# Kernel optimization log

Measured on AMD Instinct MI355X. Metric: run time of the kernel, lower is better.

The kernel has to match this reference:

```python
import functools
import jax, jax.numpy as jnp
from jax import lax
import numpy as np

D_MODEL = 1024
BATCH = 32
SEQ = 256
DEPTH = 2
DEC_BATCH = 2
DEC_SEQ = 1024
PAST_LEN = 256

GRID_W = 64
DH = 64
H_A = 8
KV_A = 2
H_B = 8
H_C = 8
H_D = 8
KV_D = 2
D_MIX_EVEN = (H_A + H_B) * DH
D_MIX_ODD = (H_C + H_D) * DH
D_FF = 2816
ADA_CHUNKS = 9
QBLOCK = 128
MLSTM_CHUNK = 64
NA_KH = 8
NA_KW = 16
NA_SLAB = 2 * NA_KW
SWA_WIN = 128
ROPE_THETA = 10000.0
ROPE_FREQS = DH // 4
ATTN_SCALE = DH ** -0.5
NEG_INF = -1e30
EPS = 1e-6
EVEN_SIZES = (H_A * DH, KV_A * DH, KV_A * DH, H_B * DH, H_B * DH, H_B * DH, 4 * H_B, H_B * DH)
ODD_SIZES = (H_C * DH, H_C * DH, H_C * DH, H_D * DH, KV_D * DH, KV_D * DH)


def rms_norm(x, g):
    xf = x.astype(jnp.float32)
    y = xf * lax.rsqrt(jnp.mean(xf * xf, axis=-1, keepdims=True) + EPS)
    return (y * g.astype(jnp.float32)).astype(x.dtype)


def modulate(h, shift, scale):
    return h * (1 + scale) + shift


def adaln(cond, w, b):
    m = jax.nn.silu(cond) @ w + b
    m = m.reshape(-1, 1, ADA_CHUNKS, D_MODEL)
    return [m[:, :, i] for i in range(ADA_CHUNKS)]


def swiglu(h, w_in, w_out):
    g, u = jnp.split(h @ w_in, 2, axis=-1)
    return (jax.nn.silu(g) * u) @ w_out


def split_cols(p, sizes):
    return jnp.split(p, np.cumsum(sizes)[:-1].tolist(), axis=-1)


def axial_rope(L, dtype):
    t = jnp.arange(L)
    pos = jnp.stack([t // GRID_W, t % GRID_W], axis=-1).astype(jnp.float32)
    freqs = ROPE_THETA ** (-jnp.arange(ROPE_FREQS, dtype=jnp.float32) / ROPE_FREQS)
    ang = (pos[:, :, None] * freqs).reshape(L, 2 * ROPE_FREQS)
    return jnp.cos(ang)[:, None, :].astype(dtype), jnp.sin(ang)[:, None, :].astype(dtype)


def apply_rope(x, cos, sin):
    x1, x2 = jnp.split(x, 2, axis=-1)
    return jnp.concatenate([x1 * cos - x2 * sin, x2 * cos + x1 * sin], axis=-1)


def attend_dense(q, k, v, sink=None):
    B, L, H, dh = q.shape
    KV = k.shape[2]
    G = H // KV
    nb = L // QBLOCK
    qb = q.reshape(B, nb, QBLOCK, KV, G, dh).swapaxes(0, 1)

    def block(qblk):
        s = jnp.einsum('bqkgd,bskd->bkgqs', qblk, k).astype(jnp.float32) * ATTN_SCALE
        if sink is None:
            p = jax.nn.softmax(s, axis=-1)
        else:
            sk = jnp.broadcast_to(sink.astype(jnp.float32).reshape(KV, G, 1, 1), s.shape[:-1] + (1,))
            p = jax.nn.softmax(jnp.concatenate([sk, s], axis=-1), axis=-1)[..., 1:]
        return jnp.einsum('bkgqs,bskd->bqkgd', p.astype(v.dtype), v)

    o = lax.map(block, qb)
    return o.swapaxes(0, 1).reshape(B, L, H * dh)


def swa_latent(q, k, v, k_ctx, v_ctx, sink):
    B, L, H, dh = q.shape
    KV = k.shape[2]
    G = H // KV
    nb = L // QBLOCK
    span = QBLOCK + 2 * SWA_WIN
    pad = ((0, 0), (SWA_WIN, SWA_WIN), (0, 0), (0, 0))
    kidx = jnp.arange(nb)[:, None] * QBLOCK + jnp.arange(span)[None, :]
    kb = jnp.pad(k, pad)[:, kidx]
    vb = jnp.pad(v, pad)[:, kidx]
    qb = q.reshape(B, nb, QBLOCK, KV, G, dh)
    s_loc = jnp.einsum('bnqkgd,bnskd->bnkgqs', qb, kb).astype(jnp.float32) * ATTN_SCALE
    qpos = jnp.arange(L).reshape(nb, QBLOCK)
    kpos = kidx - SWA_WIN
    ok = ((kpos[:, None, :] >= 0) & (kpos[:, None, :] < L)
          & (jnp.abs(kpos[:, None, :] - qpos[:, :, None]) <= SWA_WIN))
    s_loc = jnp.where(ok[None, :, None, None], s_loc, NEG_INF)
    s_ctx = jnp.einsum('bnqkgd,bskd->bnkgqs', qb, k_ctx).astype(jnp.float32) * ATTN_SCALE
    sk = jnp.broadcast_to(sink.astype(jnp.float32).reshape(1, 1, KV, G, 1, 1), s_ctx.shape[:-1] + (1,))
    p = jax.nn.softmax(jnp.concatenate([sk, s_ctx, s_loc], axis=-1), axis=-1).astype(v.dtype)
    P = k_ctx.shape[1]
    o = (jnp.einsum('bnkgqs,bskd->bnqkgd', p[..., 1:1 + P], v_ctx)
         + jnp.einsum('bnkgqs,bnskd->bnqkgd', p[..., 1 + P:], vb))
    return o.reshape(B, L, H * dh)


def na_latent(q, k, v, k_ctx, v_ctx, rpb):
    B, L, H, dh = q.shape
    rows = L // GRID_W
    kh = min(NA_KH, rows)
    ncb = GRID_W // NA_KW
    r = jnp.arange(rows)
    row_idx = jnp.clip(r - kh // 2, 0, rows - kh)[:, None] + jnp.arange(kh)[None, :]
    qcol = jnp.arange(GRID_W).reshape(ncb, NA_KW)
    col_idx = (jnp.clip(jnp.arange(ncb) * NA_KW - NA_KW // 2, 0, GRID_W - NA_SLAB)[:, None]
               + jnp.arange(NA_SLAB)[None, :])
    win_start = jnp.clip(qcol - NA_KW // 2, 0, GRID_W - NA_KW)
    col_ok = ((col_idx[:, None, :] >= win_start[..., None])
              & (col_idx[:, None, :] < win_start[..., None] + NA_KW))
    mask = jnp.broadcast_to(col_ok[:, :, None, :], (ncb, NA_KW, kh, NA_SLAB)).reshape(ncb, NA_KW, kh * NA_SLAB)
    gi = row_idx[:, None, :, None]
    gj = col_idx[None, :, None, :]
    kg = k.reshape(B, rows, GRID_W, H, dh)[:, gi, gj].reshape(B, rows, ncb, kh * NA_SLAB, H, dh)
    vg = v.reshape(B, rows, GRID_W, H, dh)[:, gi, gj].reshape(B, rows, ncb, kh * NA_SLAB, H, dh)
    qg = q.reshape(B, rows, ncb, NA_KW, H, dh)
    s_win = jnp.einsum('brnqhd,brnshd->brnhqs', qg, kg).astype(jnp.float32) * ATTN_SCALE
    dy = row_idx - r[:, None] + (NA_KH - 1)
    dx = jnp.clip(col_idx[:, None, :] - qcol[..., None] + (NA_KW - 1), 0, 2 * NA_KW - 2)
    bias = rpb.astype(jnp.float32)[:, dy[:, None, None, :, None], dx[None, :, :, None, :]]
    bias = bias.transpose(1, 2, 0, 3, 4, 5).reshape(rows, ncb, H, NA_KW, kh * NA_SLAB)
    s_win = jnp.where(mask[None, None, :, None], s_win + bias[None], NEG_INF)
    s_ctx = jnp.einsum('brnqhd,bshd->brnhqs', qg, k_ctx).astype(jnp.float32) * ATTN_SCALE
    p = jax.nn.softmax(jnp.concatenate([s_ctx, s_win], axis=-1), axis=-1).astype(v.dtype)
    P = k_ctx.shape[1]
    o = (jnp.einsum('brnhqs,bshd->brnqhd', p[..., :P], v_ctx)
         + jnp.einsum('brnhqs,brnshd->brnqhd', p[..., P:], vg))
    return o.reshape(B, L, H * dh)


def mlstm_scan(q, k, v, i_pre, f_pre, C0, n0, m0):
    B, L, H, dh = q.shape
    nc = L // MLSTM_CHUNK
    f32 = jnp.float32

    def chunks(a):
        return a.astype(f32).reshape((B, nc, MLSTM_CHUNK) + a.shape[2:]).swapaxes(0, 1)

    xs = (chunks(q), chunks(k) * (dh ** -0.5), chunks(v), chunks(i_pre),
          chunks(jax.nn.log_sigmoid(f_pre.astype(f32))))
    tri = jnp.tril(jnp.ones((MLSTM_CHUNK, MLSTM_CHUNK), dtype=bool))

    def step(carry, xc):
        C, n, m = carry
        qc, kc, vc, li, lf = xc
        li = li.swapaxes(1, 2)
        b = jnp.cumsum(lf.swapaxes(1, 2), axis=-1)
        d = jnp.where(tri, b[..., :, None] - b[..., None, :] + li[..., None, :], -jnp.inf)
        inter = b + m[..., None]
        mt = jnp.maximum(inter, d.max(axis=-1))
        w = jnp.exp(d - mt[..., None]) * jnp.einsum('bthd,bshd->bhts', qc, kc)
        w_inter = jnp.exp(inter - mt)
        num = (jnp.einsum('bhts,bshd->bhtd', w, vc)
               + w_inter[..., None] * jnp.einsum('bthk,bhkv->bhtv', qc, C))
        den = w.sum(axis=-1) + w_inter * jnp.einsum('bthk,bhk->bht', qc, n)
        h = num / jnp.maximum(jnp.abs(den), jnp.exp(-mt))[..., None]
        b_last = b[..., -1]
        dec = b_last[..., None] - b + li
        m_new = jnp.maximum(b_last + m, dec.max(axis=-1))
        ws = jnp.exp(dec - m_new[..., None])
        wc = jnp.exp(b_last + m - m_new)
        C_new = wc[..., None, None] * C + jnp.einsum('bhs,bshk,bshv->bhkv', ws, kc, vc)
        n_new = wc[..., None] * n + jnp.einsum('bhs,bshk->bhk', ws, kc)
        return (C_new, n_new, m_new), h.swapaxes(1, 2)

    (C, n, m), hs = lax.scan(step, (C0.astype(f32), n0.astype(f32), m0.astype(f32)), xs)
    return hs.swapaxes(0, 1).reshape(B, L, H, dh), C, n, m


def mlstm_bidir(qb, kb, vb, gates, ob, head_g, C0, n0, m0):
    B, L = qb.shape[:2]
    flip = lambda a: a[:, ::-1]
    hf, Cf, nf, mf = mlstm_scan(qb, kb, vb, gates[:, :, 0], gates[:, :, 1], C0[:, 0], n0[:, 0], m0[:, 0])
    hb, Cb, nb_, mb = mlstm_scan(flip(qb), flip(kb), flip(vb), flip(gates[:, :, 2]), flip(gates[:, :, 3]),
                                 C0[:, 1], n0[:, 1], m0[:, 1])
    h = (hf + flip(hb)).astype(qb.dtype)
    y = jax.nn.sigmoid(ob) * rms_norm(h, head_g.reshape(H_B, DH)).reshape(B, L, H_B * DH)
    return y, jnp.stack([Cf, Cb], axis=1), jnp.stack([nf, nb_], axis=1), jnp.stack([mf, mb], axis=1)


def even_project(h, w_in, qk_g, gate_b):
    B, L, _ = h.shape
    qa, ka, va, qb, kb, vb, gates, ob = split_cols(h @ w_in, EVEN_SIZES)
    qa = rms_norm(qa.reshape(B, L, H_A, DH), qk_g[0])
    ka = rms_norm(ka.reshape(B, L, KV_A, DH), qk_g[1])
    va = va.reshape(B, L, KV_A, DH)
    heads = lambda a: a.reshape(B, L, H_B, DH)
    gates = (gates + gate_b).reshape(B, L, 4, H_B)
    return qa, ka, va, heads(qb), heads(kb), heads(vb), gates, ob


def even_mixer_context(h, params):
    w_in, w_out, qk_g, gate_b, head_g = params
    B = h.shape[0]
    qa, ka, va, qb, kb, vb, gates, ob = even_project(h, w_in, qk_g, gate_b)
    ya = attend_dense(qa, ka, va)
    C0 = jnp.zeros((B, 2, H_B, DH, DH), jnp.float32)
    n0 = jnp.zeros((B, 2, H_B, DH), jnp.float32)
    m0 = jnp.zeros((B, 2, H_B), jnp.float32)
    yb, C, n, m = mlstm_bidir(qb, kb, vb, gates, ob, head_g, C0, n0, m0)
    return jnp.concatenate([ya, yb], axis=-1) @ w_out, (ka, va, C, n, m)


def even_mixer_latent(h, params, cache):
    w_in, w_out, qk_g, gate_b, head_g = params
    k_ctx, v_ctx, C0, n0, m0 = cache
    L = h.shape[1]
    qa, ka, va, qb, kb, vb, gates, ob = even_project(h, w_in, qk_g, gate_b)
    cos, sin = axial_rope(L, qa.dtype)
    qa, ka = apply_rope(qa, cos, sin), apply_rope(ka, cos, sin)
    ya = attend_dense(qa, jnp.concatenate([k_ctx.astype(ka.dtype), ka], axis=1),
                      jnp.concatenate([v_ctx.astype(va.dtype), va], axis=1))
    yb = mlstm_bidir(qb, kb, vb, gates, ob, head_g, C0, n0, m0)[0]
    return jnp.concatenate([ya, yb], axis=-1) @ w_out, ()

# ... rest of the reference not shown
```

## Files before the change

### kernel.hip

```cpp
#include <hip/hip_runtime.h>
#include <hip/hip_cooperative_groups.h>
#include <cstdio>
namespace cg = cooperative_groups;

#ifndef REP_MASK
#define REP_MASK 0
#endif
#ifndef SINGLE_LAUNCH
#define SINGLE_LAUNCH 1
#endif

typedef unsigned short u16;
typedef __attribute__((ext_vector_type(8))) short bf16x8;
typedef __attribute__((ext_vector_type(4))) float f32x4;
typedef __attribute__((ext_vector_type(4))) unsigned u32x4;
#define LAS __attribute__((address_space(3)))

constexpr int D = 1024, NCTX = 8192, MTOK = 10240;
constexpr int DFF = 2816, NFF = 5632;
constexpr int P0N = 2848, P0P = 3072, P1N = 2304;
constexpr int PSTR = 2944;
constexpr float EPS = 1e-6f;

enum { I_XP = 0, I_XS, I_C0K, I_C0V, I_SC, I_SN, I_SM, I_NAK, I_NAV, I_SWK, I_SWV, I_C, I_CCTX, I_NF,
       I_L0 = 14, I_L1 = 26 };
enum { L_ADAW = 0, L_ADAB, L_NORM, L_F1I, L_F1O, L_F2I, L_F2O, L_MI, L_MO, L_X0, L_X1, L_X2 };

constexpr size_t O_X = 0, O_K0 = 10485760, O_V0 = 11534336, O_C = 12582912, O_N = 14680064, O_M = 14712832,
                 O_KC1 = 14713344, O_VC1 = 18907648, O_KD1 = 23101952, O_VD1 = 24150528;

constexpr size_t SZ_WIN = (size_t)NFF * D * 2;
constexpr size_t SZ_WOUT = (size_t)D * DFF * 2;
constexpr size_t OFF_WIN = 0;
constexpr size_t OFF_WOUT = OFF_WIN + 4 * SZ_WIN;
constexpr size_t OFF_WMI0 = OFF_WOUT + 4 * SZ_WOUT;
constexpr size_t OFF_WMI1 = OFF_WMI0 + (size_t)P0P * D * 2;
constexpr size_t OFF_WMO = OFF_WMI1 + (size_t)P1N * D * 2;
constexpr size_t OFF_MOD = OFF_WMO + 2 * (size_t)D * D * 2;
constexpr size_t OFF_ROPE = OFF_MOD + 2 * 3 * 9216 * 4;
constexpr size_t OFF_CTR = OFF_ROPE + 2 * 1024 * 32 * 4;
constexpr size_t OFF_BAR = OFF_CTR + 256;
constexpr size_t OFF_ROWSS = OFF_CTR + 16384;
constexpr size_t OFF_BIAS = OFF_ROWSS + (size_t)7 * MTOK * 4;
constexpr size_t ZERO_BYTES = 16384 + (size_t)7 * MTOK * 4 + (size_t)2 * 3 * 3 * NFF * 4;
constexpr size_t OFF_XN = OFF_CTR + ZERO_BYTES;
constexpr size_t OFF_YMIX = OFF_XN + (size_t)MTOK * D * 2;
constexpr size_t OFF_HP = OFF_YMIX + (size_t)MTOK * D * 2;
constexpr size_t OFF_GATES = OFF_HP + (size_t)MTOK * PSTR * 2;
constexpr size_t OFF_STC = OFF_GATES + (size_t)MTOK * 32 * 4;
constexpr size_t OFF_STN = OFF_STC + (size_t)2560 * 4096 * 4;
constexpr size_t OFF_STM = OFF_STN + (size_t)2560 * 64 * 4;
constexpr size_t WS_TOTAL = OFF_STM + 2560 * 4;

constexpr int TS = 68;
constexpr int TILE_F = 64 * TS;
constexpr int SMEM_BYTES = 8 * TILE_F * 4 + 4096;
constexpr int NTH = 512;
constexpr int DYN_LDS = SMEM_BYTES + 32;

struct Params {
  const float* in[37];
  float* out;
  char* ws;
};
typedef const __attribute__((address_space(4))) Params* CP;

__device__ __forceinline__ int get_tid() { int t = threadIdx.x; asm volatile("" : "+v"(t)); return t; }
__device__ __forceinline__ u16 f2bf(float f) {
  unsigned u = __float_as_uint(f);
  u += 0x7fffu + ((u >> 16) & 1u);
  return (u16)(u >> 16);
}
__device__ __forceinline__ unsigned pack2(float a, float b) { return (unsigned)f2bf(a) | ((unsigned)f2bf(b) << 16); }
__device__ __forceinline__ float bflo(unsigned x) { return __uint_as_float(x << 16); }
__device__ __forceinline__ float bfhi(unsigned x) { return __uint_as_float(x & 0xffff0000u); }
__device__ __forceinline__ float grp16_sum(float v) {
  v += __shfl_xor(v, 1); v += __shfl_xor(v, 2); v += __shfl_xor(v, 4); v += __shfl_xor(v, 8); return v;
}
__device__ __forceinline__ float grp16_max(float v) {
  v = fmaxf(v, __shfl_xor(v, 1)); v = fmaxf(v, __shfl_xor(v, 2)); v = fmaxf(v, __shfl_xor(v, 4)); v = fmaxf(v, __shfl_xor(v, 8)); return v;
}
__device__ __forceinline__ float wave_sum(float v) {
  for (int o = 32; o; o >>= 1) v += __shfl_xor(v, o);
  return v;
}
__device__ __forceinline__ float wave_max(float v) {
  for (int o = 32; o; o >>= 1) v = fmaxf(v, __shfl_xor(v, o));
  return v;
}
__device__ __forceinline__ float wave_scan_add(float v, int lane) {
  for (int o = 1; o < 64; o <<= 1) { float t = __shfl_up(v, o); if (lane >= o) v += t; }
  return v;
}
__device__ __forceinline__ float wave_scan_max(float v, int lane) {
  for (int o = 1; o < 64; o <<= 1) { float t = __shfl_up(v, o); if (lane >= o) v = fmaxf(v, t); }
  return v;
}
__device__ __forceinline__ int cond_of(int row) { return row < NCTX ? 0 : 1 + ((row - NCTX) >> 10); }
__device__ __forceinline__ float sigmoidf_(float x) { return 1.f / (1.f + expf(-x)); }
__device__ __forceinline__ float logsigmoidf_(float x) { return fminf(x, 0.f) - log1pf(expf(-fabsf(x))); }

__device__ void conv_tile(const float* __restrict__ W, int K, int N, u16* __restrict__ Wt, int perm, int kt, int nt, float* T, int t, bool valid,
                          const float* shp, float* biasp) {
  {
    int r = t >> 4, c4 = t & 15;
    int c = c4 * 4;
    int src;
    if (perm == 1) src = ((nt & 3) < 2 ? 0 : DFF) + (nt >> 2) * 128 + (nt & 1) * 64 + c;
    else if (perm == 2) {
      int bj = (nt & 3) >> 1, wc = (nt & 1) * 2 + (c >> 5), w = c & 31;
      src = (nt >> 2) * 256 + wc * 64 + bj * 32 + w;
    } else src = nt * 64 + c;
    bool ok = valid && (src < N);
#pragma unroll
    for (int ps = 0; ps < 4; ++ps) {
      int k = r + ps * 16;
      float4 v = make_float4(0.f, 0.f, 0.f, 0.f);
      if (ok) v = *(const float4*)(W + (size_t)(kt * 64 + k) * N + src);
      float* tt = T + k * 65 + c;
      tt[0] = v.x; tt[1] = v.y; tt[2] = v.z; tt[3] = v.w;
    }
  }
  if (biasp && t < 192) T[4224 + t] = shp[(t >> 6) * 9216 + kt * 64 + (t & 63)];
  __syncthreads();
  if (valid && biasp && t < 192) {
    int a = t >> 6, c = t & 63;
    int src;
    if (perm == 1) src = ((nt & 3) < 2 ? 0 : DFF) + (nt >> 2) * 128 + (nt & 1) * 64 + c;
    else { int bj = (nt & 3) >> 1, wc = (nt & 1) * 2 + (c >> 5), w = c & 31; src = (nt >> 2) * 256 + wc * 64 + bj * 32 + w; }
    if (src < N) {
      const float* sh = T + 4224 + a * 64;
      float acc = 0.f;
#pragma unroll 16
      for (int k = 0; k < 64; ++k) acc += sh[k] * T[k * 65 + c];
      unsafeAtomicAdd(biasp + a * NFF + src, acc);
    }
  }
  if (valid) {
    int n = t >> 2, kp = t & 3;
    unsigned o[8];
#pragma unroll
// ... 154 lines not shown
    const float4* g = (const float4*)(p->in[I_L0 + L_NORM]);
    for (int row = blockIdx.x * 8 + w; row < MTOK; row += gridDim.x * 8) {
      const float4* src = (row < NCTX) ? (const float4*)(p->in[I_XP] + (size_t)row * D) : (const float4*)(p->in[I_XS] + (size_t)(row - NCTX) * D);
      float4* xr = (float4*)(x + (size_t)row * D);
      const float4* sc = (const float4*)(mod + (size_t)cond_of(row) * 9216 + 1024);
      float ss = 0.f;
#pragma unroll
      for (int i = 0; i < 4; ++i) {
        int q = lane + i * 64;
        float4 v = src[q];
        ss += v.x * v.x + v.y * v.y + v.z * v.z + v.w * v.w;
        xr[q] = v;
        float4 gg = g[q], s2 = sc[q];
        uint2 o = make_uint2(pack2(v.x * (gg.x * (1.f + s2.x)), v.y * (gg.y * (1.f + s2.y))), pack2(v.z * (gg.z * (1.f + s2.z)), v.w * (gg.w * (1.f + s2.w))));
        *(uint2*)(xn + (size_t)row * D + q * 4) = o;
      }
      ss = wave_sum(ss);
      if (lane == 0) rowss[row] = ss;
    }
  }
}

__device__ __forceinline__ void final_phase(CP p) {
  const int tid = get_tid(), lane = tid & 63, w = tid >> 6;
  float* x = p->out + O_X;
  const float* rowss = (const float*)(p->ws + OFF_ROWSS) + 6 * MTOK;
  const float4* g = (const float4*)p->in[I_NF];
  for (int row = blockIdx.x * 8 + w; row < MTOK; row += gridDim.x * 8) {
    float4* xr = (float4*)(x + (size_t)row * D);
    const float rstd = rsqrtf(rowss[row] * (1.f / 1024.f) + EPS);
#pragma unroll
    for (int i = 0; i < 4; ++i) {
      int q = lane + i * 64;
      float4 v = xr[q], gg = g[q];
      xr[q] = make_float4(v.x * rstd * gg.x, v.y * rstd * gg.y, v.z * rstd * gg.z, v.w * rstd * gg.w);
    }
  }
}

enum { EPI_SWIGLU = 0, EPI_RESID = 1, EPI_MIX0 = 2, EPI_MIX1 = 3 };
constexpr int BM = 256, BK = 64, HALF = 128, HT = HALF * BK, NXCD = 8, WGM = 8;

__device__ __forceinline__ int lds_byte(int r, int c) {
  int st = (r >> 4) * 2 + (c >> 5), rr = r & 15, cc = c & 31, ob = rr * 64 + cc * 2;
  return st * 1024 + (ob ^ (((ob >> 9) & 1) << 5));
}
__device__ __forceinline__ void stage_rc(int b, int& R, int& C) {
  int st = b / 1024, sb = b % 1024, swz = sb ^ (((sb >> 9) & 1) << 5);
  R = (st >> 1) * 16 + swz / 64; C = (st & 1) * 32 + (swz % 64) / 2;
}

template <int EPI>
__device__ __forceinline__ void gemm256_tile(CP p, const u16* A, const u16* Bt, const int K,
                                             const int brow, const int bcol, int l, int gchunk, float coef, int nid, u16* shm, const int tid0) {
#define SWZ_LANE() ([]() { unsigned ln = __builtin_amdgcn_mbcnt_hi(~0u, __builtin_amdgcn_mbcnt_lo(~0u, 0u)); asm volatile("" : "+v"(ln)); \
    unsigned ob = (ln & 15u) * 64u + (ln >> 4) * 16u; return ob ^ (((ob >> 9) & 1u) << 5); }())
#define SAI(b, h) ((b) * 2 + (h))
#define SBI(b, h) (4 + (b) * 2 + (h))
#define STAGE(PI, BASE, br, kt) do { \
    const char* _gb = (const char*)(BASE) + ((long)(br) * K + (long)(kt) * BK) * 2; \
    char* _lp = (char*)shm + (PI) * (HT * 2) + wave_lds; \
    __builtin_amdgcn_global_load_lds((const unsigned*)(_gb + voff0), (LAS unsigned*)(_lp), 16, 0, 0); \
    __builtin_amdgcn_global_load_lds((const unsigned*)(_gb + (long)K * 128 + voff0), (LAS unsigned*)(_lp + 8192), 16, 0, 0); } while (0)
#define LDA(dst, PI) do { unsigned _o = SWZ_LANE() + a_uni; asm volatile("" : "+v"(_o)); _o &= 0x23F0u; \
    _Pragma("unroll") for (int m = 0; m < 4; ++m) _Pragma("unroll") for (int k = 0; k < 2; ++k) \
      dst[m][k] = *reinterpret_cast<const bf16x8*>((const char*)shm + (PI) * (HT * 2) + m * 2048 + k * 1024 + _o); } while (0)
#define LDB(dst, PI) do { unsigned _o = SWZ_LANE() + b_uni; asm volatile("" : "+v"(_o)); _o &= 0x33F0u; \
    _Pragma("unroll") for (int n = 0; n < 2; ++n) _Pragma("unroll") for (int k = 0; k < 2; ++k) \
      dst[n][k] = *reinterpret_cast<const bf16x8*>((const char*)shm + (PI) * (HT * 2) + n * 2048 + k * 1024 + _o); } while (0)
#define MMA(ai, bj, At_, Bt_) do { __builtin_amdgcn_s_setprio(1); \
    _Pragma("unroll") for (int m = 0; m < 4; ++m) _Pragma("unroll") for (int n = 0; n < 2; ++n) _Pragma("unroll") for (int k = 0; k < 2; ++k) \
      acc[ai][bj][m][n] = __builtin_amdgcn_mfma_f32_16x16x32_bf16(At_[m][k], Bt_[n][k], acc[ai][bj][m][n], 0, 0, 0); \
    __builtin_amdgcn_s_setprio(0); } while (0)
#define WAIT_V(n) asm volatile("s_waitcnt vmcnt(" #n ")" ::: "memory")
#define WAIT_L(n) asm volatile("s_waitcnt lgkmcnt(" #n ")" ::: "memory")
#define BAR __builtin_amdgcn_s_barrier()
#define SCHED __builtin_amdgcn_sched_barrier(0)
  const int wid = __builtin_amdgcn_readfirstlane(tid0 >> 6), wr = wid >> 2, wc = wid & 3;
  const int wave_lds = (wid & 7) * 1024;
  unsigned voff0;
  { int r_, c_; stage_rc(tid0 * 16, r_, c_); voff0 = (unsigned)(r_ * K + c_) * 2u; }
  const unsigned a_uni = (unsigned)(wr * 8192), b_uni = (unsigned)(wc * 4096);
  f32x4 acc[2][2][4][2];
#pragma unroll
  for (int a = 0; a < 2; ++a)
#pragma unroll
    for (int b = 0; b < 2; ++b)
#pragma unroll
      for (int m = 0; m < 4; ++m)
#pragma unroll
        for (int n = 0; n < 2; ++n) acc[a][b][m][n] = (f32x4){0.f, 0.f, 0.f, 0.f};
  bf16x8 At[4][2], B0[2][2], B1[2][2];
  const int nt = K / BK;
  WAIT_V(0);
  __syncthreads();
  STAGE(SBI(0, 0), Bt, bcol, 0); STAGE(SAI(0, 0), A, brow, 0);
  STAGE(SBI(0, 1), Bt, bcol + HALF, 0); STAGE(SAI(0, 1), A, brow + HALF, 0);
  if (wr == 1) BAR;
  WAIT_V(4); BAR;
  STAGE(SBI(1, 0), Bt, bcol, 1); STAGE(SAI(1, 0), A, brow, 1); STAGE(SBI(1, 1), Bt, bcol + HALF, 1);
  WAIT_V(6); BAR;
  for (int t = 0; t < nt - 2; t += 2) {
    LDB(B0, SBI(0, 0)); SCHED; LDA(At, SAI(0, 0)); STAGE(SAI(1, 1), A, brow + HALF, t + 1);
    WAIT_L(8); BAR; WAIT_L(0); MMA(0, 0, At, B0); BAR; SCHED;
    LDB(B1, SBI(0, 1)); STAGE(SBI(0, 0), Bt, bcol, t + 2);
    BAR; WAIT_L(0); MMA(0, 1, At, B1); BAR;
    LDA(At, SAI(0, 1)); STAGE(SAI(0, 0), A, brow, t + 2);
    BAR; WAIT_L(0); MMA(1, 0, At, B0); BAR; SCHED;
    STAGE(SBI(0, 1), Bt, bcol + HALF, t + 2);
    WAIT_V(6); BAR; MMA(1, 1, At, B1); BAR;
    LDB(B0, SBI(1, 0)); SCHED; LDA(At, SAI(1, 0)); STAGE(SAI(0, 1), A, brow + HALF, t + 2);
    WAIT_L(8); BAR; WAIT_L(0); MMA(0, 0, At, B0); BAR; SCHED;
    LDB(B1, SBI(1, 1)); STAGE(SBI(1, 0), Bt, bcol, t + 3);
    BAR; WAIT_L(0); MMA(0, 1, At, B1); BAR;
    LDA(At, SAI(1, 1)); STAGE(SAI(1, 0), A, brow, t + 3);
    BAR; WAIT_L(0); MMA(1, 0, At, B0); BAR; SCHED;
    STAGE(SBI(1, 1), Bt, bcol + HALF, t + 3);
    WAIT_V(6); BAR; MMA(1, 1, At, B1); BAR;
  }
  { LDB(B0, SBI(0, 0)); LDA(At, SAI(0, 0)); STAGE(SAI(1, 1), A, brow + HALF, nt - 1);
    BAR; WAIT_L(0); MMA(0, 0, At, B0); BAR;
    LDB(B1, SBI(0, 1)); BAR; WAIT_L(0); MMA(0, 1, At, B1); BAR;
    LDA(At, SAI(0, 1)); WAIT_V(4); BAR; WAIT_L(0); MMA(1, 0, At, B0); MMA(1, 1, At, B1); BAR; }
  { LDB(B0, SBI(1, 0)); LDA(At, SAI(1, 0)); WAIT_V(2); BAR; WAIT_L(0); MMA(0, 0, At, B0); BAR;
    LDB(B1, SBI(1, 1)); WAIT_V(0); BAR; WAIT_L(0); MMA(0, 1, At, B1); BAR;
    LDA(At, SAI(1, 1)); BAR; WAIT_L(0); MMA(1, 0, At, B0); MMA(1, 1, At, B1); BAR; }
  if (wr == 0) BAR;
#undef SAI
#undef SWZ_LANE
#undef SBI
#undef STAGE
#undef LDA
#undef LDB
#undef MMA
#undef WAIT_V
#undef WAIT_L
#undef BAR
#undef SCHED
  unsigned lane_e = __builtin_amdgcn_mbcnt_hi(~0u, __builtin_amdgcn_mbcnt_lo(~0u, 0u));
  asm volatile("" : "+v"(lane_e));
  const int lane = (int)lane_e, fr = lane & 15, fq = lane >> 4, tid = wid * 64 + lane;
  if (EPI == EPI_SWIGLU) {
    u16* H = (u16*)(p->ws + OFF_HP);
    const int hcl = wc * 32 + fr;
    const int hc0 = (bcol >> 1) + hcl;
    const float* rowss = (const float*)(p->ws + OFF_ROWSS) + (size_t)nid * MTOK;
    const float* bias = (const float*)(p->ws + OFF_BIAS) + (size_t)(nid * 3 + cond_of(brow)) * NFF;
    float bg[2], bu[2];
#pragma unroll
    for (int n = 0; n < 2; ++n) { bg[n] = bias[hc0 + n * 16]; bu[n] = bias[DFF + hc0 + n * 16]; }
    u16* Hs = shm;
#pragma unroll
    for (int ai = 0; ai < 2; ++ai)
#pragma unroll
      for (int m = 0; m < 4; ++m)
#pragma unroll
        for (int j = 0; j < 4; ++j) {
          const int rl = ai * 128 + wr * 64 + m * 16 + fq * 4 + j;
          const float rstd = rsqrtf(rowss[brow + rl] * (1.f / 1024.f) + EPS);
#pragma unroll
          for (int n = 0; n < 2; ++n) {
            float g = acc[ai][0][m][n][j] * rstd + bg[n], u = acc[ai][1][m][n][j] * rstd + bu[n];
            float h = g / (1.f + __expf(-g)) * u;
            Hs[rl * 136 + hcl + n * 16] = f2bf(h);
          }
        }
    __syncthreads();
#pragma unroll
    for (int i = 0; i < 8; ++i) {
      const int q = tid + 512 * i, r = q >> 4, c = q & 15;
      const u32x4 v = *(const u32x4*)(Hs + r * 136 + c * 8);
      *(u32x4*)(H + (size_t)(brow + r) * DFF + (bcol >> 1) + c * 8) = v;
    }
  } else if (EPI == EPI_RESID) {
    float* x = p->out + O_X;
    const float* mod = (const float*)(p->ws + OFF_MOD);
    u16* xn = (u16*)(p->ws + OFF_XN);
    float* rowss = (float*)(p->ws + OFF_ROWSS) + (size_t)nid * MTOK;
    const int cnd = cond_of(brow);
    const bool has_next = nid < 6;
    const int ln = (nid % 6) / 3, wn = nid % 3;
    const int col4 = bcol + lane * 4;
    float4 gt4 = *(const float4*)(mod + (l * 3 + cnd) * 9216 + gchunk * 1024 + col4);
    gt4.x *= coef; gt4.y *= coef; gt4.z *= coef; gt4.w *= coef;
    float4 gs4 = make_float4(0.f, 0.f, 0.f, 0.f);
    if (has_next) {
      const float4 ng = *(const float4*)(p->in[(ln ? I_L1 : I_L0) + L_NORM] + wn * 1024 + col4);
      const float4 sc = *(const float4*)(mod + (ln * 3 + cnd) * 9216 + (3 * wn + 1) * 1024 + col4);
      gs4 = make_float4(ng.x * (1.f + sc.x), ng.y * (1.f + sc.y), ng.z * (1.f + sc.z), ng.w * (1.f + sc.w));
    }
    float* Cs = (float*)shm;
    float4 xv0[16], xv1[16];
#pragma unroll
    for (int i = 0; i < 16; ++i) xv0[i] = *(const float4*)(x + (size_t)(brow + wid + 8 * i) * D + col4);
#pragma unroll
    for (int bj = 0; bj < 2; ++bj)
#pragma unroll
      for (int m = 0; m < 4; ++m)
#pragma unroll
        for (int n = 0; n < 2; ++n)
#pragma unroll
          for (int j = 0; j < 4; ++j)
            Cs[(wr * 64 + m * 16 + fq * 4 + j) * 260 + bj * 128 + wc * 32 + n * 16 + fr] = acc[0][bj][m][n][j];
    __syncthreads();
#pragma unroll
    for (int ai = 0; ai < 2; ++ai) {
      if (ai) {
#pragma unroll
        for (int i = 0; i < 16; ++i) xv1[i] = *(const float4*)(x + (size_t)(brow + 128 + wid + 8 * i) * D + col4);
        __syncthreads();
#pragma unroll
        for (int bj = 0; bj < 2; ++bj)
#pragma unroll
          for (int m = 0; m < 4; ++m)
#pragma unroll
            for (int n = 0; n < 2; ++n)
#pragma unroll
              for (int j = 0; j < 4; ++j)
                Cs[(wr * 64 + m * 16 + fq * 4 + j) * 260 + bj * 128 + wc * 32 + n * 16 + fr] = acc[1][bj][m][n][j];
        __syncthreads();
      }
#pragma unroll
      for (int i = 0; i < 16; ++i) {
        const int r = wid + 8 * i;
        const int row = brow + ai * 128 + r;
        const float4 a = *(const float4*)(Cs + r * 260 + lane * 4);
        float4 xv = ai ? xv1[i] : xv0[i];
        xv.x += gt4.x * a.x; xv.y += gt4.y * a.y; xv.z += gt4.z * a.z; xv.w += gt4.w * a.w;
        *(float4*)(x + (size_t)row * D + col4) = xv;
        float ss = xv.x * xv.x + xv.y * xv.y + xv.z * xv.z + xv.w * xv.w;
        if (has_next) *(uint2*)(xn + (size_t)row * D + col4) = make_uint2(pack2(xv.x * gs4.x, xv.y * gs4.y), pack2(xv.z * gs4.z, xv.w * gs4.w));
        ss = wave_sum(ss);
        if (lane == 0 && nid < 7) unsafeAtomicAdd(rowss + row, ss);
      }
    }
  } else {
    u16* proj = (u16*)(p->ws + OFF_HP);
// ... 41 lines not shown
#pragma unroll
              for (int n = 0; n < 2; ++n) {
                int col = c0 + bj * 32 + n * 16 + fr;
                float v = acc[ai][bj][m][n][j] * rstd + bz[bj][n];
                if (col < 2336) gates[(size_t)row * 32 + (col - 2304)] = v + gb[col - 2304];
                else if (col < P0N) Pst[(row - brow) * 264 + (col - bcol)] = f2bf(v);
              }
          }
    } else {
#pragma unroll
      for (int ai = 0; ai < 2; ++ai)
#pragma unroll
        for (int m = 0; m < 4; ++m)
#pragma unroll
          for (int j = 0; j < 4; ++j) {
            int row = brow + ai * 128 + wr * 64 + m * 16 + fq * 4 + j;
            const float rstd0 = rsqrtf(rowss[row] * (1.f / 1024.f) + EPS);
            float v0 = acc[ai][0][m][0][j] * rstd0 + bz[0][0], v1 = acc[ai][0][m][1][j] * rstd0 + bz[0][1];
            float v2 = acc[ai][1][m][0][j] * rstd0 + bz[1][0], v3 = acc[ai][1][m][1][j] * rstd0 + bz[1][1];
            if (do_norm) {
              float ss = v0 * v0 + v1 * v1 + v2 * v2 + v3 * v3;
              ss = grp16_sum(ss);
              float rstd = rsqrtf(ss * (1.f / 64.f) + EPS);
              v0 = v0 * rstd * ng[fr]; v1 = v1 * rstd * ng[16 + fr]; v2 = v2 * rstd * ng[32 + fr]; v3 = v3 * rstd * ng[48 + fr];
            }
            if (do_rope) {
              int tk = (row - NCTX) & 1023;
              float ca = rc[tk * 32 + fr], sa = rc[32768 + tk * 32 + fr];
              float cb = rc[tk * 32 + 16 + fr], sb = rc[32768 + tk * 32 + 16 + fr];
              float a0 = v0 * ca - v2 * sa, a2 = v2 * ca + v0 * sa;
              float a1 = v1 * cb - v3 * sb, a3 = v3 * cb + v1 * sb;
              v0 = a0; v1 = a1; v2 = a2; v3 = a3;
            }
            u16* pr = Pst + (row - brow) * 264 + (c0 - bcol) + fr;
            pr[0] = f2bf(v0); pr[16] = f2bf(v1); pr[32] = f2bf(v2); pr[48] = f2bf(v3);
            if (o32) {
              float* o = o32 + (size_t)row * ostr + fr;
              o[0] = v0; o[16] = v1; o[32] = v2; o[48] = v3;
            }
          }
    }
    __syncthreads();
#pragma unroll 1
    for (int i = 0; i < 16; ++i) {
      const int q = tid + 512 * i, r = q >> 5, c = q & 31;
      const int col = bcol + c * 8;
      if (col < PSTR) *(u32x4*)(proj + (size_t)(brow + r) * PSTR + col) = *(const u32x4*)(Pst + r * 264 + c * 8);
    }
  }
}

template <int EPI>
__device__ __forceinline__ void gemm_phase(CP p, const u16* A, const u16* Bt, int K, int nN, int l, int gchunk, float coef, int nid, u16* smem, int side = 0) {
  const int tid = get_tid();
  const int nM = MTOK / BM, nwg = nM * nN;
  for (int t = blockIdx.x; t < nwg; t += gridDim.x) {
    int wgid = t;
    { int q = nwg / NXCD, r = nwg % NXCD, xcd = wgid % NXCD, off = wgid / NXCD;
      wgid = (xcd < r ? xcd * (q + 1) : r * (q + 1) + (xcd - r) * q) + off; }
    int nig = WGM * nN, gid = wgid / nig, fm = gid * WGM, gsz = min(nM - fm, WGM);
    int pm = fm + ((wgid % nig) % gsz), pn = (wgid % nig) / gsz;
    gemm256_tile<EPI>(p, A, Bt, K, pm * BM, pn * BM, l, gchunk, coef, nid, smem, tid);
  }
  if (EPI == EPI_RESID && side) { __syncthreads(); conv_side_job(p, side, nwg, (float*)smem); }
}

__device__ __forceinline__ void load_tile_bf16(float* dst, const u16* src, long rstride, float scale, int tid) {
  int r = tid >> 2, part = tid & 3;
  const uint4* s = (const uint4*)(src + (long)r * rstride + part * 16);
  uint4 a = s[0], b = s[1];
  float4* d = (float4*)(dst + r * TS + part * 16);
  d[0] = make_float4(bflo(a.x) * scale, bfhi(a.x) * scale, bflo(a.y) * scale, bfhi(a.y) * scale);
  d[1] = make_float4(bflo(a.z) * scale, bfhi(a.z) * scale, bflo(a.w) * scale, bfhi(a.w) * scale);
  d[2] = make_float4(bflo(b.x) * scale, bfhi(b.x) * scale, bflo(b.y) * scale, bfhi(b.y) * scale);
  d[3] = make_float4(bflo(b.z) * scale, bfhi(b.z) * scale, bflo(b.w) * scale, bfhi(b.w) * scale);
}
__device__ __forceinline__ void tile_ld_regs(const u16* src, long rstride, int tid, uint4& a, uint4& b) {
  int r = tid >> 2, part = tid & 3;
  const uint4* s = (const uint4*)(src + (long)r * rstride + part * 16);
  a = s[0]; b = s[1];
}
__device__ __forceinline__ void tile_st_regs(float* dst, int tid, const uint4& a, const uint4& b, float scale) {
  int r = tid >> 2, part = tid & 3;
  float4* d = (float4*)(dst + r * TS + part * 16);
  d[0] = make_float4(bflo(a.x) * scale, bfhi(a.x) * scale, bflo(a.y) * scale, bfhi(a.y) * scale);
  d[1] = make_float4(bflo(a.z) * scale, bfhi(a.z) * scale, bflo(a.w) * scale, bfhi(a.w) * scale);
  d[2] = make_float4(bflo(b.x) * scale, bfhi(b.x) * scale, bflo(b.y) * scale, bfhi(b.y) * scale);
  d[3] = make_float4(bflo(b.z) * scale, bfhi(b.z) * scale, bflo(b.w) * scale, bfhi(b.w) * scale);
}
__device__ __forceinline__ void load_tile_f32(float* dst, const float* src, long rstride, int tid) {
  int r = tid >> 2, part = tid & 3;
  const float4* s = (const float4*)(src + (long)r * rstride + part * 16);
  float4* d = (float4*)(dst + r * TS + part * 16);
  d[0] = s[0]; d[1] = s[1]; d[2] = s[2]; d[3] = s[3];
}
typedef __attribute__((ext_vector_type(2))) float f32x2;
__device__ __forceinline__ void qk_micro(const float* Qs, const float* Ks, int ty, int tx, float s[4][4]) {
  f32x2 s2[4][4];
#pragma unroll
  for (int i = 0; i < 4; ++i)
#pragma unroll
    for (int j = 0; j < 4; ++j) s2[i][j] = (f32x2){0.f, 0.f};
#pragma unroll 2
  for (int d4 = 0; d4 < 16; ++d4) {
    f32x4 q[4], k[4];
#pragma unroll
    for (int i = 0; i < 4; ++i) q[i] = *(const f32x4*)(Qs + (ty * 4 + i) * TS + d4 * 4);
#pragma unroll
    for (int j = 0; j < 4; ++j) k[j] = *(const f32x4*)(Ks + (tx + 16 * j) * TS + d4 * 4);
#pragma unroll
    for (int i = 0; i < 4; ++i)
#pragma unroll
      for (int j = 0; j < 4; ++j) {
        s2[i][j] += q[i].xy * k[j].xy;
        s2[i][j] += q[i].zw * k[j].zw;
// ... 568 lines not shown
__device__ __forceinline__ void xcd_barrier(const XcdBarrier& b) {
  asm volatile("s_waitcnt vmcnt(0)" ::: "memory");
  __syncthreads();
  if (threadIdx.x == 0) {
    unsigned* bar = b.bar;
    __builtin_amdgcn_s_waitcnt(0);
    unsigned nloc = b.st[0], nx = b.st[1];
    if (nloc == 0u) { xcd_barrier_complete(bar, b.x, nloc, nx); b.st[0] = nloc; b.st[1] = nx; }
    const unsigned old = xb_add(&bar[XB_XSUB(b.x)], 1u);
    const unsigned gen = old / nloc;
    if (old + 1u == (gen + 1u) * nloc) {
      __builtin_amdgcn_fence(__ATOMIC_RELEASE, "agent");
      asm volatile("s_waitcnt vmcnt(0)" ::: "memory");
      const unsigned og = xb_add(&bar[XB_TOP], 1u);
      const unsigned tg = og / nx;
      if (og + 1u == (tg + 1u) * nx) xb_add(&bar[XB_TOPGEN], 1u);
      else XB_SPIN(xb_ld(&bar[XB_TOPGEN]) == tg, bar);
      __builtin_amdgcn_fence(__ATOMIC_ACQUIRE, "agent");
      xb_add(&bar[XB_XGEN(b.x)], 1u);
      asm volatile("s_waitcnt vmcnt(0)" ::: "memory");
    } else {
      XB_SPIN(xb_ld(&bar[XB_XGEN(b.x)]) == gen, bar);
      __builtin_amdgcn_fence(__ATOMIC_ACQUIRE, "agent");
      asm volatile("s_waitcnt vmcnt(0)" ::: "memory");
    }
  }
  __syncthreads();
}

constexpr int NPHASE = 18;
__device__ __forceinline__ void run_phase(CP p, int ph, char* smem, int* s_item, const int dry) {
  float* smf = (float*)smem;
  u16* smh = (u16*)smem;
  const u16* xn = (const u16*)(p->ws + OFF_XN);
  const u16* hp = (const u16*)(p->ws + OFF_HP);
  const u16* ymix = (const u16*)(p->ws + OFF_YMIX);
  if (ph == 0) { prep_a_phase(p, smf); return; }
  if (ph == 1) { prep_b_phase(p, smf, dry); return; }
  if (ph == 17) { final_phase(p); return; }
  const int l = (ph >= 10) ? 1 : 0;
  int q = ph - (l ? 10 : 2);
  if (l == 1 && q >= 4) q += 1;
  if (q == 0 || q == 6) {
    const int f = (q == 6) ? 1 : 0;
    gemm_phase<EPI_SWIGLU>(p, xn, (const u16*)(p->ws + OFF_WIN + (l * 2 + f) * SZ_WIN), 1024, 22, l, 0, 0.f, l * 3 + (f ? 2 : 0), smh);
    return;
  }
  if (q == 1 || q == 5 || q == 7) {
    const u16* A = (q == 5) ? ymix : hp;
    const u16* Bt = (q == 5) ? (const u16*)(p->ws + OFF_WMO + (size_t)l * D * D * 2)
                             : (const u16*)(p->ws + OFF_WOUT + (l * 2 + (q == 7 ? 1 : 0)) * SZ_WOUT);
    const int K = (q == 5) ? 1024 : DFF;
    const int gch = (q == 1) ? 2 : (q == 5 ? 5 : 8);
    const float coef = dry ? 0.f : ((q == 5) ? 1.f : 0.5f);
    const int nid_next = l * 3 + ((q == 1) ? 1 : (q == 5 ? 2 : 3));
    gemm_phase<EPI_RESID>(p, A, Bt, K, 4, l, gch, coef, dry ? 7 : nid_next, smh, dry ? 0 : (l == 0 ? (q == 1 ? 1 : (q == 5 ? 2 : 3)) : (q == 1 ? 4 : 0)));
    return;
  }
  if (q == 2) {
    if (l == 0) gemm_phase<EPI_MIX0>(p, xn, (const u16*)(p->ws + OFF_WMI0), 1024, 12, l, 0, 0.f, 1, smh);
    else gemm_phase<EPI_MIX1>(p, xn, (const u16*)(p->ws + OFF_WMI1), 1024, 9, l, 0, 0.f, 4, smh);
    return;
  }
  if (q == 3) { if (l == 0) mix0_phase_a(p, smf, s_item, dry * 3); else mix1_phase(p, smf, s_item, dry * 3); return; }
  if (q == 4) { mix0_phase_b(p, smf, s_item, dry * 3); return; }
}

__global__ void __launch_bounds__(512, 2) mega(Params kp, int ph0, int ph1, int dry) {
  extern __shared__ __attribute__((aligned(16))) char smem[];
  int* s_item_p = (int*)(smem + SMEM_BYTES);
  uint4* xb_words_p = (uint4*)(smem + SMEM_BYTES + 16);
  if (threadIdx.x == 0) *xb_words_p = make_uint4(0u, 0u, 0u, 0u);
  __syncthreads();
  XcdBarrier xb = xcd_barrier_post((unsigned*)(kp.ws + OFF_BAR), (volatile LAS unsigned*)xb_words_p);
  if (ph1 < 0) cg::this_grid().sync();
  for (int ph = ph0; ph < ph1; ++ph) {
    if (ph > ph0) xcd_barrier(xb);
    CP p = (CP)__builtin_amdgcn_kernarg_segment_ptr();
    asm volatile("" : "+s"(p));
    run_phase(p, ph, smem, s_item_p, dry);
  }
}

extern "C" void kernel_launch(void* const* d_in, const int* in_sizes, int n_in, void* d_out, int out_size, void* d_ws,
                              size_t ws_size, hipStream_t stream) {
  static int grid_blocks = 0;
  if (!grid_blocks) {
    int dev = 0, cus = 0, per_cu = 0;
    hipGetDevice(&dev);
    hipDeviceGetAttribute(&cus, hipDeviceAttributeMultiprocessorCount, dev);
    hipFuncSetAttribute((const void*)mega, hipFuncAttributeMaxDynamicSharedMemorySize, DYN_LDS);
    hipOccupancyMaxActiveBlocksPerMultiprocessor(&per_cu, mega, NTH, DYN_LDS);
    if (per_cu > 1) per_cu = 1;
    if (per_cu < 1) per_cu = 1;
    grid_blocks = cus * per_cu;
  }
  if (ws_size < WS_TOTAL) fprintf(stderr, "workspace too small: %zu < %zu\n", ws_size, (size_t)WS_TOTAL);
  Params p{};
  for (int i = 0; i < 37; ++i) p.in[i] = (const float*)d_in[i];
  p.out = (float*)d_out;
  p.ws = (char*)d_ws;
  hipMemsetAsync((char*)d_ws + OFF_CTR, 0, ZERO_BYTES, stream);
#if SINGLE_LAUNCH
  int ph0 = 0, ph1 = NPHASE, dry = 0;
  void* args[] = {&p, &ph0, &ph1, &dry};
  hipError_t e = hipLaunchCooperativeKernel((void*)mega, dim3(grid_blocks), dim3(NTH), args, DYN_LDS, stream);
  if (e != hipSuccess) fprintf(stderr, "cooperative launch failed: %s (grid %d)\n", hipGetErrorString(e), grid_blocks);
#else
  for (int ph = 0; ph < NPHASE; ++ph) {
    mega<<<grid_blocks, NTH, DYN_LDS, stream>>>(p, ph, ph + 1, 0);
    const bool g1 = (ph == 2 || ph == 8 || ph == 10 || ph == 15), g2 = (ph == 3 || ph == 9 || ph == 11 || ph == 16);
    const bool mi = (ph == 4 || ph == 12), mo = (ph == 7 || ph == 14), mx = (ph == 5 || ph == 6 || ph == 13);
    if (((REP_MASK & 1) && g1) || ((REP_MASK & 2) && g2) || ((REP_MASK & 4) && (mi || mo)) || ((REP_MASK & 8) && mx) ||
        ((REP_MASK & 16) && ph == 0) || ((REP_MASK & 32) && ph == 1))
      mega<<<grid_blocks, NTH, DYN_LDS, stream>>>(p, ph, ph + 1, 1);
  }
#endif
}
```

Baseline: 1.574 ms.

## Restructure GEMM main loop to stage full A/B halves together and cut barriers

Reorders the GEMM K-loop so that both B halves are loaded together and both A halves are staged together. Each pair of MFMA blocks then shares one barrier pair, which reduces the number of s_barrier and waitcnt points per iteration. It also replaces shuffle-based wave and group reductions with DPP and readlane, and recomputes the thread id inside the tile from an LDS table keyed by the hardware wave slot, to reduce register pressure. The restructured prefetch changes how deep the copy-compute overlap is, and the wave-slot table relies on HW_ID semantics being stable.

```diff
diff --git a/kernel.hip b/kernel.hip
--- a/kernel.hip
+++ b/kernel.hip
@@ -56,7 +56,7 @@
 constexpr int TILE_F = 64 * TS;
 constexpr int SMEM_BYTES = 8 * TILE_F * 4 + 4096;
 constexpr int NTH = 512;
-constexpr int DYN_LDS = SMEM_BYTES + 32;
+constexpr int DYN_LDS = SMEM_BYTES + 64 + 256;
 
 struct Params {
   const float* in[37];
@@ -65,7 +65,16 @@
 };
 typedef const __attribute__((address_space(4))) Params* CP;
 
-__device__ __forceinline__ int get_tid() { int t = threadIdx.x; asm volatile("" : "+v"(t)); return t; }
+constexpr int TIDTAB_OFF = SMEM_BYTES + 64;
+__device__ __forceinline__ int hw_wave_slot() { return (int)(__builtin_amdgcn_s_getreg((5 << 11) | 4) & 63u); }
+__device__ __forceinline__ int get_tid() {
+  extern __shared__ __attribute__((aligned(16))) char smem[];
+  const volatile LAS int* tab = (const volatile LAS int*)(smem + TIDTAB_OFF);
+  int wv = tab[hw_wave_slot()];
+  int t = wv * 64 + (int)__builtin_amdgcn_mbcnt_hi(~0u, __builtin_amdgcn_mbcnt_lo(~0u, 0u));
+  asm volatile("" : "+v"(t));
+  return t;
+}
 __device__ __forceinline__ u16 f2bf(float f) {
   unsigned u = __float_as_uint(f);
   u += 0x7fffu + ((u >> 16) & 1u);
@@ -74,19 +83,24 @@
 __device__ __forceinline__ unsigned pack2(float a, float b) { return (unsigned)f2bf(a) | ((unsigned)f2bf(b) << 16); }
 __device__ __forceinline__ float bflo(unsigned x) { return __uint_as_float(x << 16); }
 __device__ __forceinline__ float bfhi(unsigned x) { return __uint_as_float(x & 0xffff0000u); }
+template <int CTRL>
+__device__ __forceinline__ float dpp_mov(float v) {
+  return __builtin_bit_cast(float, __builtin_amdgcn_update_dpp(0, __builtin_bit_cast(int, v), CTRL, 0xF, 0xF, true));
+}
 __device__ __forceinline__ float grp16_sum(float v) {
-  v += __shfl_xor(v, 1); v += __shfl_xor(v, 2); v += __shfl_xor(v, 4); v += __shfl_xor(v, 8); return v;
+  v += dpp_mov<0xB1>(v); v += dpp_mov<0x4E>(v); v += dpp_mov<0x141>(v); v += dpp_mov<0x140>(v); return v;
 }
 __device__ __forceinline__ float grp16_max(float v) {
-  v = fmaxf(v, __shfl_xor(v, 1)); v = fmaxf(v, __shfl_xor(v, 2)); v = fmaxf(v, __shfl_xor(v, 4)); v = fmaxf(v, __shfl_xor(v, 8)); return v;
-}
+  v = fmaxf(v, dpp_mov<0xB1>(v)); v = fmaxf(v, dpp_mov<0x4E>(v)); v = fmaxf(v, dpp_mov<0x141>(v)); v = fmaxf(v, dpp_mov<0x140>(v)); return v;
+}
+__device__ __forceinline__ float rl_f(float v, int l) { return __builtin_bit_cast(float, __builtin_amdgcn_readlane(__builtin_bit_cast(int, v), l)); }
 __device__ __forceinline__ float wave_sum(float v) {
-  for (int o = 32; o; o >>= 1) v += __shfl_xor(v, o);
-  return v;
+  v = grp16_sum(v);
+  return (rl_f(v, 0) + rl_f(v, 16)) + (rl_f(v, 32) + rl_f(v, 48));
 }
 __device__ __forceinline__ float wave_max(float v) {
-  for (int o = 32; o; o >>= 1) v = fmaxf(v, __shfl_xor(v, o));
-  return v;
+  v = grp16_max(v);
+  return fmaxf(fmaxf(rl_f(v, 0), rl_f(v, 16)), fmaxf(rl_f(v, 32), rl_f(v, 48)));
 }
 __device__ __forceinline__ float wave_scan_add(float v, int lane) {
   for (int o = 1; o < 64; o <<= 1) { float t = __shfl_up(v, o); if (lane >= o) v += t; }
@@ -347,7 +361,7 @@
 
 template <int EPI>
 __device__ __forceinline__ void gemm256_tile(CP p, const u16* A, const u16* Bt, const int K,
-                                             const int brow, const int bcol, int l, int gchunk, float coef, int nid, u16* shm, const int tid0) {
+                                             const int brow, const int bcol, int l, int gchunk, float coef, int nid, u16* shm) {
 #define SWZ_LANE() ([]() { unsigned ln = __builtin_amdgcn_mbcnt_hi(~0u, __builtin_amdgcn_mbcnt_lo(~0u, 0u)); asm volatile("" : "+v"(ln)); \
     unsigned ob = (ln & 15u) * 64u + (ln >> 4) * 16u; return ob ^ (((ob >> 9) & 1u) << 5); }())
 #define SAI(b, h) ((b) * 2 + (h))
@@ -371,6 +385,8 @@
 #define WAIT_L(n) asm volatile("s_waitcnt lgkmcnt(" #n ")" ::: "memory")
 #define BAR __builtin_amdgcn_s_barrier()
 #define SCHED __builtin_amdgcn_sched_barrier(0)
+  const int tid0 = get_tid();
+  const int coef_bits = __builtin_amdgcn_readfirstlane(__float_as_int(coef));
   const int wid = __builtin_amdgcn_readfirstlane(tid0 >> 6), wr = wid >> 2, wc = wid & 3;
   const int wave_lds = (wid & 7) * 1024;
   unsigned voff0;
@@ -392,34 +408,27 @@
   STAGE(SBI(0, 0), Bt, bcol, 0); STAGE(SAI(0, 0), A, brow, 0);
   STAGE(SBI(0, 1), Bt, bcol + HALF, 0); STAGE(SAI(0, 1), A, brow + HALF, 0);
   if (wr == 1) BAR;
-  WAIT_V(4); BAR;
-  STAGE(SBI(1, 0), Bt, bcol, 1); STAGE(SAI(1, 0), A, brow, 1); STAGE(SBI(1, 1), Bt, bcol + HALF, 1);
-  WAIT_V(6); BAR;
+  STAGE(SBI(1, 0), Bt, bcol, 1); STAGE(SBI(1, 1), Bt, bcol + HALF, 1);
+  WAIT_V(4); BAR; BAR;
   for (int t = 0; t < nt - 2; t += 2) {
-    LDB(B0, SBI(0, 0)); SCHED; LDA(At, SAI(0, 0)); STAGE(SAI(1, 1), A, brow + HALF, t + 1);
-    WAIT_L(8); BAR; WAIT_L(0); MMA(0, 0, At, B0); BAR; SCHED;
-    LDB(B1, SBI(0, 1)); STAGE(SBI(0, 0), Bt, bcol, t + 2);
-    BAR; WAIT_L(0); MMA(0, 1, At, B1); BAR;
-    LDA(At, SAI(0, 1)); STAGE(SAI(0, 0), A, brow, t + 2);
-    BAR; WAIT_L(0); MMA(1, 0, At, B0); BAR; SCHED;
-    STAGE(SBI(0, 1), Bt, bcol + HALF, t + 2);
-    WAIT_V(6); BAR; MMA(1, 1, At, B1); BAR;
-    LDB(B0, SBI(1, 0)); SCHED; LDA(At, SAI(1, 0)); STAGE(SAI(0, 1), A, brow + HALF, t + 2);
-    WAIT_L(8); BAR; WAIT_L(0); MMA(0, 0, At, B0); BAR; SCHED;
-    LDB(B1, SBI(1, 1)); STAGE(SBI(1, 0), Bt, bcol, t + 3);
-    BAR; WAIT_L(0); MMA(0, 1, At, B1); BAR;
-    LDA(At, SAI(1, 1)); STAGE(SAI(1, 0), A, brow, t + 3);
-    BAR; WAIT_L(0); MMA(1, 0, At, B0); BAR; SCHED;
-    STAGE(SBI(1, 1), Bt, bcol + HALF, t + 3);
-    WAIT_V(6); BAR; MMA(1, 1, At, B1); BAR;
-  }
-  { LDB(B0, SBI(0, 0)); LDA(At, SAI(0, 0)); STAGE(SAI(1, 1), A, brow + HALF, nt - 1);
-    BAR; WAIT_L(0); MMA(0, 0, At, B0); BAR;
-    LDB(B1, SBI(0, 1)); BAR; WAIT_L(0); MMA(0, 1, At, B1); BAR;
-    LDA(At, SAI(0, 1)); WAIT_V(4); BAR; WAIT_L(0); MMA(1, 0, At, B0); MMA(1, 1, At, B1); BAR; }
-  { LDB(B0, SBI(1, 0)); LDA(At, SAI(1, 0)); WAIT_V(2); BAR; WAIT_L(0); MMA(0, 0, At, B0); BAR;
-    LDB(B1, SBI(1, 1)); WAIT_V(0); BAR; WAIT_L(0); MMA(0, 1, At, B1); BAR;
-    LDA(At, SAI(1, 1)); BAR; WAIT_L(0); MMA(1, 0, At, B0); MMA(1, 1, At, B1); BAR; }
+    LDB(B0, SBI(0, 0)); LDB(B1, SBI(0, 1)); SCHED; LDA(At, SAI(0, 0));
+    STAGE(SAI(1, 0), A, brow, t + 1); STAGE(SAI(1, 1), A, brow + HALF, t + 1);
+    WAIT_L(8); BAR; WAIT_L(0); MMA(0, 0, At, B0); MMA(0, 1, At, B1); BAR; SCHED;
+    LDA(At, SAI(0, 1)); STAGE(SBI(0, 0), Bt, bcol, t + 2); STAGE(SBI(0, 1), Bt, bcol + HALF, t + 2);
+    WAIT_V(4); WAIT_L(0); BAR; MMA(1, 0, At, B0); MMA(1, 1, At, B1); BAR; SCHED;
+    LDB(B0, SBI(1, 0)); LDB(B1, SBI(1, 1)); SCHED; LDA(At, SAI(1, 0));
+    STAGE(SAI(0, 0), A, brow, t + 2); STAGE(SAI(0, 1), A, brow + HALF, t + 2);
+    WAIT_L(8); BAR; WAIT_L(0); MMA(0, 0, At, B0); MMA(0, 1, At, B1); BAR; SCHED;
+    LDA(At, SAI(1, 1)); STAGE(SBI(1, 0), Bt, bcol, t + 3); STAGE(SBI(1, 1), Bt, bcol + HALF, t + 3);
+    WAIT_V(4); WAIT_L(0); BAR; MMA(1, 0, At, B0); MMA(1, 1, At, B1); BAR; SCHED;
+  }
+  { LDB(B0, SBI(0, 0)); LDB(B1, SBI(0, 1)); SCHED; LDA(At, SAI(0, 0));
+    STAGE(SAI(1, 0), A, brow, nt - 1); STAGE(SAI(1, 1), A, brow + HALF, nt - 1);
+    WAIT_L(8); BAR; WAIT_L(0); MMA(0, 0, At, B0); MMA(0, 1, At, B1); BAR; SCHED;
+    LDA(At, SAI(0, 1)); WAIT_V(0); WAIT_L(0); BAR; MMA(1, 0, At, B0); MMA(1, 1, At, B1); BAR; SCHED;
+    LDB(B0, SBI(1, 0)); LDB(B1, SBI(1, 1)); SCHED; LDA(At, SAI(1, 0));
+    BAR; WAIT_L(0); MMA(0, 0, At, B0); MMA(0, 1, At, B1); BAR; SCHED;
+    LDA(At, SAI(1, 1)); WAIT_L(0); BAR; MMA(1, 0, At, B0); MMA(1, 1, At, B1); BAR; }
   if (wr == 0) BAR;
 #undef SAI
 #undef SWZ_LANE
@@ -477,7 +486,8 @@
     const int ln = (nid % 6) / 3, wn = nid % 3;
     const int col4 = bcol + lane * 4;
     float4 gt4 = *(const float4*)(mod + (l * 3 + cnd) * 9216 + gchunk * 1024 + col4);
-    gt4.x *= coef; gt4.y *= coef; gt4.z *= coef; gt4.w *= coef;
+    int cbl = coef_bits; asm volatile("" : "+s"(cbl)); const float cf = __int_as_float(cbl);
+    gt4.x *= cf; gt4.y *= cf; gt4.z *= cf; gt4.w *= cf;
     float4 gs4 = make_float4(0.f, 0.f, 0.f, 0.f);
     if (has_next) {
       const float4 ng = *(const float4*)(p->in[(ln ? I_L1 : I_L0) + L_NORM] + wn * 1024 + col4);
@@ -625,7 +635,6 @@
 
 template <int EPI>
 __device__ __forceinline__ void gemm_phase(CP p, const u16* A, const u16* Bt, int K, int nN, int l, int gchunk, float coef, int nid, u16* smem, int side = 0) {
-  const int tid = get_tid();
   const int nM = MTOK / BM, nwg = nM * nN;
   for (int t = blockIdx.x; t < nwg; t += gridDim.x) {
     int wgid = t;
@@ -633,7 +642,7 @@
       wgid = (xcd < r ? xcd * (q + 1) : r * (q + 1) + (xcd - r) * q) + off; }
     int nig = WGM * nN, gid = wgid / nig, fm = gid * WGM, gsz = min(nM - fm, WGM);
     int pm = fm + ((wgid % nig) % gsz), pn = (wgid % nig) / gsz;
-    gemm256_tile<EPI>(p, A, Bt, K, pm * BM, pn * BM, l, gchunk, coef, nid, smem, tid);
+    gemm256_tile<EPI>(p, A, Bt, K, pm * BM, pn * BM, l, gchunk, coef, nid, smem);
   }
   if (EPI == EPI_RESID && side) { __syncthreads(); conv_side_job(p, side, nwg, (float*)smem); }
 }
@@ -1308,7 +1317,7 @@
                              : (const u16*)(p->ws + OFF_WOUT + (l * 2 + (q == 7 ? 1 : 0)) * SZ_WOUT);
     const int K = (q == 5) ? 1024 : DFF;
     const int gch = (q == 1) ? 2 : (q == 5 ? 5 : 8);
-    const float coef = dry ? 0.f : ((q == 5) ? 1.f : 0.5f);
+    const float coef = __int_as_float(dry ? 0 : ((q == 5) ? 0x3f800000 : 0x3f000000));
     const int nid_next = l * 3 + ((q == 1) ? 1 : (q == 5 ? 2 : 3));
     gemm_phase<EPI_RESID>(p, A, Bt, K, 4, l, gch, coef, dry ? 7 : nid_next, smh, dry ? 0 : (l == 0 ? (q == 1 ? 1 : (q == 5 ? 2 : 3)) : (q == 1 ? 4 : 0)));
     return;
@@ -1327,6 +1336,7 @@
   int* s_item_p = (int*)(smem + SMEM_BYTES);
   uint4* xb_words_p = (uint4*)(smem + SMEM_BYTES + 16);
   if (threadIdx.x == 0) *xb_words_p = make_uint4(0u, 0u, 0u, 0u);
+  if ((threadIdx.x & 63) == 0) ((volatile int*)(smem + TIDTAB_OFF))[hw_wave_slot()] = (int)(threadIdx.x >> 6);
   __syncthreads();
   XcdBarrier xb = xcd_barrier_post((unsigned*)(kp.ws + OFF_BAR), (volatile LAS unsigned*)xb_words_p);
   if (ph1 < 0) cg::this_grid().sync();
```

New measurement: 1.500 ms. 4.7% less time.
